# Kernel optimization log

Hardware: AMD Instinct MI355X
Metric: run time of the kernel (lower is better)

## Reference

```python
"""One inference step (1 trunk layer) of a hybrid decoder with parallel head groups.

Each layer: pre-RMSNorm -> ONE combined input projection whose columns are split into
  * mixer B: dilated sliding-window softmax attention (LongNet mixture of dilations),
    3 dilation groups (window, dilation) = (128,1), (512,4), (2048,16), 4 heads x 128 each,
    per-head QK RMS-norm, T5 relative-position bias (32 log buckets, one shared table),
    the 3 groups combined per position and head slot with weights = normalised softmax
    denominators (softmax over the groups' log-sum-exp values)
  * mixer A: chunked gMLP spatial gating, 4 channel groups x 128: u * (W_s v + b), W_s a
    causal lower-triangular 128x128 position-mixing matrix per group, chunks of 128 positions
-> concat [combined attention (512) | gMLP (512)] -> ONE output projection -> residual
-> pre-RMSNorm -> squared-ReLU MLP (4*D_MODEL) -> residual.

Inputs:
  x_prompt (BATCH, SEQ, D_MODEL), x_sample (DEC_BATCH, DEC_SEQ, D_MODEL)
  cache_kv_w{128,512,2048} (DEPTH, DEC_BATCH, 2, min(W, PAST_LEN), 4, 128): QK-normed keys
    (index 0) and values (index 1) of the last min(W, PAST_LEN) positions, per dilation group.
Outputs (tuple):
  y_prompt (BATCH, SEQ, D_MODEL), y_sample (DEC_BATCH, DEC_SEQ, D_MODEL),
  kv_w128_prompt / kv_w512_prompt / kv_w2048_prompt (DEPTH, BATCH, 2, min(W, SEQ), 4, 128):
    window buffers the prompt leaves behind,
  kv_w128_sample / kv_w512_sample / kv_w2048_sample (DEPTH, DEC_BATCH, 2, DEC_SEQ, 4, 128):
    new K/V rows of the sample tokens (to be appended to the window buffers),
  gmlp_v_sample (DEPTH, DEC_BATCH, DEC_SEQ, 512): normalised v rows of the new gMLP chunk.
"""
import math
import jax, jax.numpy as jnp
from jax import lax

D_MODEL = 2048
BATCH = 2
SEQ = 4096
DEPTH = 1
DEC_BATCH = 8
DEC_SEQ = 4
PAST_LEN = 16384

HEAD_DIM = 128
N_MIX_HEADS = D_MODEL // HEAD_DIM
GMLP_GROUPS = N_MIX_HEADS // 4
GMLP_GW = HEAD_DIM
GMLP_W = GMLP_GROUPS * GMLP_GW
DIL_WINDOWS = (128, 512, 2048)
DIL_RATES = (1, 4, 16)
N_DIL = len(DIL_WINDOWS)
H_PER = (N_MIX_HEADS - GMLP_GROUPS) // N_DIL
N_ATTN_HEADS = N_DIL * H_PER
ATTN_W = N_ATTN_HEADS * HEAD_DIM
D_IN = 3 * ATTN_W + 2 * GMLP_W
D_OUT_MIX = H_PER * HEAD_DIM + GMLP_W
CHUNK = 128
QBLK = 128
D_FF = 4 * D_MODEL
NUM_BUCKETS = 32
MAX_EXACT = NUM_BUCKETS // 2
REL_MAX_DIST = 2048
EPS = 1e-6


def rms_norm(x, g):
    xf = x.astype(jnp.float32)
    y = xf * lax.rsqrt(jnp.mean(xf * xf, axis=-1, keepdims=True) + EPS)
    return (y * g.astype(jnp.float32)).astype(x.dtype)


def t5_bucket(dist):
    is_small = dist < MAX_EXACT
    d = jnp.maximum(dist, 1).astype(jnp.float32)
    large = MAX_EXACT + (jnp.log(d / MAX_EXACT) / math.log(REL_MAX_DIST / MAX_EXACT)
                         * (NUM_BUCKETS - MAX_EXACT)).astype(jnp.int32)
    large = jnp.minimum(large, NUM_BUCKETS - 1)
    return jnp.where(is_small, dist, large)


def dilated_attn_prompt(q, k, v, bias_tab, dil, nk):
    """Causal dilated window attention over a full sequence.
    q,k,v (B,S,H,Dh); keys at distances 0, dil, ..., nk*dil. Positions are regrouped
    by residue mod dil (stride gather), giving window-nk causal attention on each
    residue subsequence, computed as banded 128-query blocks (previous + current block).
    Returns o (B,S,H,Dh) float32 and log-sum-exp (B,S,H) float32."""
    B, S, H, Dh = q.shape
    span = dil * QBLK
    Sp = -(-S // span) * span
    M = Sp // dil
    nb = M // QBLK

    def to_blocks(a):
        a = jnp.pad(a, ((0, 0), (0, Sp - S), (0, 0), (0, 0)))
        return a.reshape(B, M, dil, H, Dh).transpose(0, 2, 1, 3, 4).reshape(B, dil, nb, QBLK, H, Dh)

    def band(a):
        prev = jnp.pad(a[:, :, :-1], ((0, 0), (0, 0), (1, 0), (0, 0), (0, 0), (0, 0)))
        return jnp.concatenate([prev, a], axis=3)

    qb = to_blocks(q)
    kband = band(to_blocks(k))
    vband = band(to_blocks(v))
    i = jnp.arange(QBLK)[:, None]
    j = jnp.arange(2 * QBLK)[None, :]
    sub = i + QBLK - j
    blk = jnp.arange(nb)[:, None, None]
    valid = (sub >= 0) & (sub <= nk) & (blk * QBLK + j - QBLK >= 0)
    bias = bias_tab[t5_bucket(jnp.clip(sub, 0, nk) * dil)]
    bias = bias.astype(jnp.float32).transpose(2, 0, 1)
    s = jnp.einsum('brnqhd,brnkhd->brnhqk', qb, kband,
                   preferred_element_type=jnp.float32) * (HEAD_DIM ** -0.5) + bias
    s = jnp.where(valid[None, None, :, None], s, -jnp.inf)
    m = jnp.max(s, axis=-1, keepdims=True)
    p = jnp.exp(s - m)
    den = jnp.sum(p, axis=-1, keepdims=True)
    o = jnp.einsum('brnhqk,brnkhd->brnqhd', p / den, vband.astype(jnp.float32))
    lse = (m + jnp.log(den))[..., 0]
    o = o.reshape(B, dil, M, H, Dh).transpose(0, 2, 1, 3, 4).reshape(B, Sp, H, Dh)[:, :S]
    lse = lse.transpose(0, 1, 2, 4, 3).reshape(B, dil, M, H).transpose(0, 2, 1, 3).reshape(B, Sp, H)[:, :S]
    return o, lse


def dilated_attn_sample(q, k_new, v_new, kv_cache, bias_tab, dil, nk):
    """Dilated window attention for DEC_SEQ new tokens reading a window buffer.
    q,k_new,v_new (DB,T,H,Dh); kv_cache (DB,2,L,H,Dh) holds positions PAST_LEN-L..PAST_LEN-1."""
    L = kv_cache.shape[2]
    T = q.shape[1]
    k_all = jnp.concatenate([kv_cache[:, 0], k_new], axis=1)
    v_all = jnp.concatenate([kv_cache[:, 1], v_new], axis=1)
    steps = jnp.arange(nk + 1)
    idx = L + jnp.arange(T)[:, None] - steps[None, :] * dil
    valid = idx >= 0
    idxc = jnp.maximum(idx, 0)
    kg = k_all[:, idxc]
    vg = v_all[:, idxc]
    bias = bias_tab[t5_bucket(steps * dil)].astype(jnp.float32).T
    s = jnp.einsum('bthd,btkhd->bthk', q, kg,
                   preferred_element_type=jnp.float32) * (HEAD_DIM ** -0.5) + bias
    s = jnp.where(valid[None, :, None, :], s, -jnp.inf)
    m = jnp.max(s, axis=-1, keepdims=True)
    p = jnp.exp(s - m)
    den = jnp.sum(p, axis=-1, keepdims=True)
    o = jnp.einsum('bthk,btkhd->bthd', p / den, vg.astype(jnp.float32))
    return o, (m + jnp.log(den))[..., 0]


def spatial_gate(u, g, w_s, b_s):
    """gMLP causal chunked spatial gating: u * (W_s g + b) within 128-position chunks.
    u,g (B,S,GMLP_W); w_s (G,CHUNK,CHUNK); b_s (G,CHUNK)."""
    B, S, _ = u.shape
    c = min(S, CHUNK)
    n = S // c
    wm = w_s[:, :c, :c] * jnp.tril(jnp.ones((c, c), w_s.dtype))
    gb = g.reshape(B, n, c, GMLP_GROUPS, GMLP_GW)
    mixed = jnp.einsum('gts,bnsgd->bntgd', wm, gb) + b_s[:, :c].T[None, None, :, :, None]
    return u * mixed.reshape(B, S, GMLP_W)


def decoder_layer(x, caches, norm_mix, w_in, q_norm, k_norm, gmlp_v_norm, gmlp_w, gmlp_b,
                  w_out, norm_ffn, w_up, w_down, rel_bias):
    B, S, _ = x.shape
    h = rms_norm(x, norm_mix)
    z = h @ w_in
    q = rms_norm(z[..., :ATTN_W].reshape(B, S, N_DIL, H_PER, HEAD_DIM), q_norm)
    k = rms_norm(z[..., ATTN_W:2 * ATTN_W].reshape(B, S, N_DIL, H_PER, HEAD_DIM), k_norm)
    v = z[..., 2 * ATTN_W:3 * ATTN_W].reshape(B, S, N_DIL, H_PER, HEAD_DIM)
    u = jax.nn.gelu(z[..., 3 * ATTN_W:3 * ATTN_W + GMLP_W], approximate=False)
    g = rms_norm(jax.nn.gelu(z[..., 3 * ATTN_W + GMLP_W:], approximate=False), gmlp_v_norm)

    outs, lses, new_kv = [], [], []
    for gi in range(N_DIL):
        win, dil = DIL_WINDOWS[gi], DIL_RATES[gi]
        nk = win // dil
        bias_g = rel_bias[:, gi * H_PER:(gi + 1) * H_PER]
        qg, kg, vg = q[:, :, gi], k[:, :, gi], v[:, :, gi]
        if caches is None:
            o, lse = dilated_attn_prompt(qg, kg, vg, bias_g, dil, nk)
            keep = min(win, S)
            new_kv.append(jnp.stack([kg[:, S - keep:], vg[:, S - keep:]], axis=1))
        else:
            o, lse = dilated_attn_sample(qg, kg, vg, caches[gi], bias_g, dil, nk)
            new_kv.append(jnp.stack([kg, vg], axis=1))
        outs.append(o)
        lses.append(lse)
    alpha = jax.nn.softmax(jnp.stack(lses, axis=0), axis=0)
    attn = jnp.einsum('gbsh,gbshd->bshd', alpha, jnp.stack(outs, axis=0))
    attn = attn.reshape(B, S, H_PER * HEAD_DIM).astype(x.dtype)
    gm = spatial_gate(u, g, gmlp_w, gmlp_b)
    x = x + jnp.concatenate([attn, gm], axis=-1) @ w_out
    h2 = rms_norm(x, norm_ffn)
    x = x + jnp.square(jax.nn.relu(h2 @ w_up)) @ w_down
    return x, new_kv, g


def setup_inputs(seed: int = 0) -> dict:
    key = jax.random.key(seed)
    ks = jax.random.split(key, 20)
    f32 = jnp.float32

    def nrm(k, shape, scale):
        return jax.random.normal(k, shape, f32) * scale

    def gain(k, shape):
        return 1.0 + nrm(k, shape, 0.02)

    return {
        "x_prompt": nrm(ks[0], (BATCH, SEQ, D_MODEL), 1.0),
        "x_sample": nrm(ks[1], (DEC_BATCH, DEC_SEQ, D_MODEL), 1.0),
        "cache_kv_w128": nrm(ks[2], (DEPTH, DEC_BATCH, 2, min(DIL_WINDOWS[0], PAST_LEN), H_PER, HEAD_DIM), 1.0),
        "cache_kv_w512": nrm(ks[3], (DEPTH, DEC_BATCH, 2, min(DIL_WINDOWS[1], PAST_LEN), H_PER, HEAD_DIM), 1.0),
        "cache_kv_w2048": nrm(ks[4], (DEPTH, DEC_BATCH, 2, min(DIL_WINDOWS[2], PAST_LEN), H_PER, HEAD_DIM), 1.0),
        "norm_mix": gain(ks[5], (DEPTH, D_MODEL)),
        "w_in": nrm(ks[6], (DEPTH, D_MODEL, D_IN), D_MODEL ** -0.5),
        "q_norm": gain(ks[7], (DEPTH, HEAD_DIM)),
        "k_norm": gain(ks[8], (DEPTH, HEAD_DIM)),
        "rel_bias": nrm(ks[9], (NUM_BUCKETS, N_ATTN_HEADS), 0.5),
        "gmlp_v_norm": gain(ks[10], (DEPTH, GMLP_W)),
        "gmlp_w": nrm(ks[11], (DEPTH, GMLP_GROUPS, CHUNK, CHUNK), CHUNK ** -0.5),
        "gmlp_b": gain(ks[12], (DEPTH, GMLP_GROUPS, CHUNK)),
        "w_out": nrm(ks[13], (DEPTH, D_OUT_MIX, D_MODEL), D_OUT_MIX ** -0.5),
        "norm_ffn": gain(ks[14], (DEPTH, D_MODEL)),
        "w_up": nrm(ks[15], (DEPTH, D_MODEL, D_FF), D_MODEL ** -0.5),
        "w_down": nrm(ks[16], (DEPTH, D_FF, D_MODEL), D_FF ** -0.5),
    }


def reference(x_prompt, x_sample, cache_kv_w128, cache_kv_w512, cache_kv_w2048, norm_mix, w_in,
              q_norm, k_norm, rel_bias, gmlp_v_norm, gmlp_w, gmlp_b, w_out, norm_ffn, w_up, w_down):
    caches = (cache_kv_w128, cache_kv_w512, cache_kv_w2048)
    yp, ys = x_prompt, x_sample
    new_p = [[] for _ in range(N_DIL)]
    new_s = [[] for _ in range(N_DIL)]
    gv = []
    for l in range(DEPTH):
        params = (norm_mix[l], w_in[l], q_norm[l], k_norm[l], gmlp_v_norm[l], gmlp_w[l], gmlp_b[l],
                  w_out[l], norm_ffn[l], w_up[l], w_down[l], rel_bias)
        yp, kv_p, _ = decoder_layer(yp, None, *params)
        ys, kv_s, g_s = decoder_layer(ys, (caches[0][l], caches[1][l], caches[2][l]), *params)
        for gi in range(N_DIL):
            new_p[gi].append(kv_p[gi])
            new_s[gi].append(kv_s[gi])
        gv.append(g_s)
    kv_w128_prompt = jnp.stack(new_p[0], axis=0)
    kv_w512_prompt = jnp.stack(new_p[1], axis=0)
    kv_w2048_prompt = jnp.stack(new_p[2], axis=0)
    kv_w128_sample = jnp.stack(new_s[0], axis=0)
    kv_w512_sample = jnp.stack(new_s[1], axis=0)
    kv_w2048_sample = jnp.stack(new_s[2], axis=0)
    gmlp_v_sample = jnp.stack(gv, axis=0)
    return (yp, ys, kv_w128_prompt, kv_w512_prompt, kv_w2048_prompt,
            kv_w128_sample, kv_w512_sample, kv_w2048_sample, gmlp_v_sample)
```

## Files before the change

### kernel.hip

```cpp
#include <hip/hip_runtime.h>
#include <cstdio>
#include <cstdint>

#ifndef MK_N_LAUNCHES
#define MK_N_LAUNCHES 1
#endif
#ifndef PROBE_LO
#define PROBE_LO -1
#define PROBE_HI -1
#endif
#ifndef PROBE_SKIP
#define PROBE_SKIP 0
#endif

constexpr int DM = 2048, SEQ = 4096, NB = 2, MP = NB * SEQ  , MS = 32  , MV = MP + MS  , MPAD = 8448  ;
constexpr int DIN = 5632, DMIX = 1024, DFF = 8192;
constexpr int ZQ = 0, ZK = 1536, ZV = 3072, ZU = 4608, ZG = 5120;
constexpr float EPS = 1e-6f;
constexpr float LOG2E = 1.4426950408889634f;
constexpr float QSCALE = 0.08838834764831845f * 1.4426950408889634f;
constexpr size_t OUT_Y = 0;
constexpr size_t OUT_KVP0 = (size_t)MV * DM;
constexpr size_t OUT_KVP1 = OUT_KVP0 + 2 * 2 * 128 * 512;
constexpr size_t OUT_KVP2 = OUT_KVP1 + 2 * 2 * 512 * 512;
// ... 427 lines not shown

#define LDS_WAIT() asm volatile("s_waitcnt lgkmcnt(0)" ::: "memory")
__device__ __forceinline__ int t5_bucket(int dist) {
    if (dist < 16) return dist;
    const float v = log2f((float)dist * (1.0f / 16.0f)) * (16.0f / 7.0f);
    const int b = 16 + (int)v;
    return b > 31 ? 31 : b;
}
typedef short v4i16_t __attribute__((ext_vector_type(4)));
__device__ __forceinline__ s16x4 tr4(const LAS unsigned char* p) { return __builtin_bit_cast(s16x4, __builtin_amdgcn_ds_read_tr16_b64_v4i16((LAS v4i16_t*)p)); }
__device__ __forceinline__ int kswz(int j) { return ((j >> 1) & 12) | (j & 3); }
__device__ __forceinline__ int vswz(int j) { return (j & 3) | (((j >> 3) & 1) << 2); }

struct P0Item { const float* W; bf16_t* WT; const float* sc; int K, N, k0, n0; };
__device__ __forceinline__ void p0_load(const P0Item& q, f32x4 (&w)[8], int lane) {
    const float* p = q.W + (size_t)(q.k0 + (lane >> 3)) * q.N + q.n0 + 4 * (lane & 7);
#pragma unroll
    for (int i = 0; i < 8; ++i) w[i] = __builtin_nontemporal_load((const f32x4*)(p + (size_t)(8 * i) * q.N));
}
__device__ __forceinline__ void p0_to_lds(const P0Item& q, const f32x4 (&w)[8], LAS float* scr, int lane) {
#pragma unroll
    for (int i = 0; i < 8; ++i) { const int kk = 8 * i + (lane >> 3); f32x4 v = w[i]; if (q.sc) v = v * q.sc[q.k0 + kk];
        LAS float* d = scr + kk * 33 + 4 * (lane & 7); d[0] = v.x; d[1] = v.y; d[2] = v.z; d[3] = v.w; }
    LDS_WAIT(); asm volatile("" ::: "memory");
}
__device__ __forceinline__ void p0_from_lds(const P0Item& q, LAS float* scr, int lane) {
    const int c = lane & 7;
#pragma unroll
    for (int j = 0; j < 4; ++j) { const int n = (lane >> 3) + 8 * j; const LAS float* s = scr + (8 * c) * 33 + n;
        u32x4 o; o.x = cvt_pk_bf16(s[0 * 33], s[1 * 33]); o.y = cvt_pk_bf16(s[2 * 33], s[3 * 33]); o.z = cvt_pk_bf16(s[4 * 33], s[5 * 33]); o.w = cvt_pk_bf16(s[6 * 33], s[7 * 33]);
        *(u32x4*)(q.WT + (size_t)(q.n0 + n) * q.K + q.k0 + 8 * c) = o; }
    LDS_WAIT(); asm volatile("" ::: "memory");
}

constexpr int P0_I_IN = (DM / 64) * (DIN / 32), P0_I_OUT = (DMIX / 64) * (DM / 32), P0_I_UP = (DM / 64) * (DFF / 32), P0_I_DN = (DFF / 64) * (DM / 32);
constexpr int P0_NITEMS = P0_I_IN + P0_I_OUT + P0_I_UP + P0_I_DN;
struct P0Weights { const float *w_in, *w_out, *w_up, *w_down, *norm_ffn; bf16_t *WinT, *WoutT, *WupT, *WdnT; };
__device__ __forceinline__ P0Item p0_sel(const P0Weights& w, int it) {
    P0Item q; int r = it;
    if (r < P0_I_IN) { q.W = w.w_in; q.WT = w.WinT; q.sc = nullptr; q.K = DM; q.N = DIN; }
    else if ((r -= P0_I_IN) < P0_I_OUT) { q.W = w.w_out; q.WT = w.WoutT; q.sc = nullptr; q.K = DMIX; q.N = DM; }
    else if ((r -= P0_I_OUT) < P0_I_UP) { q.W = w.w_up; q.WT = w.WupT; q.sc = w.norm_ffn; q.K = DM; q.N = DFF; }
    else { r -= P0_I_UP; q.W = w.w_down; q.WT = w.WdnT; q.sc = nullptr; q.K = DFF; q.N = DM; }
    const int nblk = q.N / 32; q.k0 = 64 * (r / nblk); q.n0 = 32 * (r % nblk); return q;
}
struct Args {
    const float* in[17]; float* out; unsigned char* ws; int ph_lo, ph_hi, li, pad;
};

struct AttnDesc { int g, b, hh, r, blk, dil; const bf16_t* Zb; size_t kstride; };
__device__ __forceinline__ AttnDesc attn_decode(const bf16_t* Z, int item) {
    AttnDesc d; d.g = item >> 8; const int rem = item & 255; d.b = rem >> 7; d.hh = (rem >> 5) & 3; const int rb = rem & 31, sh = 2 * d.g;
    d.dil = 1 << sh; d.r = rb >> (5 - sh); d.blk = rb & ((32 >> sh) - 1);
    d.kstride = (size_t)d.dil * DIN;
    d.Zb = Z + (size_t)(d.b * SEQ + d.r) * DIN + d.g * 512 + d.hh * 128;
    return d;
}
__device__ __forceinline__ void attn_load(const AttnDesc& d, u32x4 (&kreg)[8], u32x4 (&vreg)[8], bf16x8 (&qf)[4], int tid, int lane, int wid) {
    const int n = lane & 15, fq = lane >> 4, iq = 16 * wid + n;
    const bf16_t* qsrc = d.Zb + (size_t)(128 * d.blk + iq) * d.kstride + 8 * fq;
#pragma unroll
    for (int ks = 0; ks < 4; ++ks) qf[ks] = *(const bf16x8*)(qsrc + 32 * ks);
    const int j0 = tid >> 4, c = tid & 15;
    const bf16_t* src0 = d.Zb + (size_t)((long)(128 * (d.blk - 1) + j0)) * d.kstride + c * 8;
    const size_t istep = 32 * d.kstride;
#pragma unroll
    for (int i = 0; i < 8; ++i) {
        if (d.blk > 0 || i >= 4) { const bf16_t* src = src0 + i * istep; kreg[i] = *(const u32x4*)(src + ZK); vreg[i] = *(const u32x4*)(src + ZV); }
        else { kreg[i] = (u32x4){0u, 0u, 0u, 0u}; vreg[i] = kreg[i]; }
    }
}
__device__ __forceinline__ void attn_stage(const AttnDesc& d, const u32x4 (&kreg)[8], const u32x4 (&vreg)[8], LAS unsigned char* lds, LAS unsigned char* xl, const float* relb, int tid) {
    LAS unsigned char* Kl = lds; LAS unsigned char* Vl = lds + 65536; LAS float* bl = (LAS float*)xl;
    const int j0 = tid >> 4, c = tid & 15;
    LAS unsigned char* kd = Kl + j0 * 256 + ((c ^ kswz(j0)) << 4);
    LAS unsigned char* vd = Vl + j0 * 256 + ((((c >> 1) ^ vswz(j0)) << 5) | ((c & 1) << 4));
#pragma unroll
    for (int i = 0; i < 8; ++i) { *(LAS u32x4*)(kd + i * 8192) = kreg[i]; *(LAS u32x4*)(vd + i * 8192) = vreg[i]; }
    if (tid < 192) { const int dist = tid - 32; bl[tid] = (dist >= 0 && dist <= 128) ? relb[t5_bucket(dist * d.dil) * 12 + d.g * 4 + d.hh] * LOG2E : -INFINITY; }
}
__device__ __forceinline__ void attn_compute(const AttnDesc& d, const bf16x8 (&qf)[4], LAS unsigned char* lds, LAS unsigned char* xl, bf16_t* OG, float* LSE, int lane, int wid) {
    const LAS unsigned char* Kl = lds; const LAS unsigned char* Vl = lds + 65536; const LAS float* bl = (const LAS float*)xl;
    const int n = lane & 15, fq = lane >> 4, iq = 16 * wid + n, blk = d.blk;
    const int G0 = wid >> 1;
    f32x4 sc[5][2];
#pragma unroll
    for (int gi = 0; gi < 5; ++gi) {
        const int G = G0 + gi;
        sc[gi][0] = (f32x4){0.f, 0.f, 0.f, 0.f}; sc[gi][1] = sc[gi][0];
        if (blk == 0 && G < 4) { sc[gi][0] = (f32x4){-INFINITY, -INFINITY, -INFINITY, -INFINITY}; sc[gi][1] = sc[gi][0]; }
        else {
#pragma unroll
            for (int bb = 0; bb < 2; ++bb) {
                const LAS unsigned char* kp = Kl + (32 * G + 8 * (n >> 2) + 4 * bb + (n & 3)) * 256;
#pragma unroll
                for (int ks = 0; ks < 4; ++ks) {
                    const bf16x8 kf = *(const LAS bf16x8*)(kp + (((4 * ks + fq) ^ n) << 4));
                    sc[gi][bb] = __builtin_amdgcn_mfma_f32_16x16x32_bf16(kf, qf[ks], sc[gi][bb], 0, 0, 0);
                }
            }
        }
        __builtin_amdgcn_sched_barrier(0);
    }
    float mx = -INFINITY;
    const LAS float* blp = bl + (iq + 128 + 32 - 32 * G0 - 8 * fq);
#pragma unroll
    for (int gi = 0; gi < 5; ++gi)
#pragma unroll
        for (int bb = 0; bb < 2; ++bb)
#pragma unroll
            for (int e = 0; e < 4; ++e) {
                const float s = sc[gi][bb][e] + blp[-(32 * gi + 4 * bb + e)];
                sc[gi][bb][e] = s; mx = fmaxf(mx, s);
            }
    mx = fmaxf(mx, __shfl_xor(mx, 16)); mx = fmaxf(mx, __shfl_xor(mx, 32));
    float l = 0.f;
    bf16x8 pf[5];
#pragma unroll
    for (int gi = 0; gi < 5; ++gi) {
        float p[8];
#pragma unroll
        for (int bb = 0; bb < 2; ++bb)
#pragma unroll
            for (int e = 0; e < 4; ++e) { p[4 * bb + e] = __builtin_amdgcn_exp2f(sc[gi][bb][e] - mx); l += p[4 * bb + e]; }
        u32x4 w; w.x = cvt_pk_bf16(p[0], p[1]); w.y = cvt_pk_bf16(p[2], p[3]); w.z = cvt_pk_bf16(p[4], p[5]); w.w = cvt_pk_bf16(p[6], p[7]);
        pf[gi] = __builtin_bit_cast(bf16x8, w);
    }
    l += __shfl_xor(l, 16); l += __shfl_xor(l, 32);
    f32x4 oacc[8];
#pragma unroll
    for (int db = 0; db < 8; ++db) oacc[db] = (f32x4){0.f, 0.f, 0.f, 0.f};
    const int sv = (n >> 2) | ((fq & 1) << 2);
#pragma unroll
    for (int gi = 0; gi < 5; ++gi) {
        const int G = G0 + gi;
        if (blk > 0 || G >= 4) {
            const LAS unsigned char* vp = Vl + (32 * G + 8 * fq + (n >> 2)) * 256 + 8 * (n & 3);
#pragma unroll
            for (int db = 0; db < 8; ++db) {
                const LAS unsigned char* a = vp + ((db ^ sv) << 5);
                const s16x4 lo = tr4(a), hi = tr4(a + 1024);
                const bf16x8 vf = (bf16x8){lo[0], lo[1], lo[2], lo[3], hi[0], hi[1], hi[2], hi[3]};
                oacc[db] = __builtin_amdgcn_mfma_f32_16x16x32_bf16(vf, pf[gi], oacc[db], 0, 0, 0);
            }
        }
        __builtin_amdgcn_sched_barrier(0);
    }
    const float inv = 1.0f / l;
    const size_t row = (size_t)(d.b * SEQ + d.r) + (size_t)d.dil * (128 * blk + iq);
    bf16_t* op = OG + ((size_t)d.g * MPAD + row) * 512 + d.hh * 128 + 4 * fq;
#pragma unroll
    for (int db = 0; db < 8; ++db) { u32x2 w; w.x = cvt_pk_bf16(oacc[db].x * inv, oacc[db].y * inv); w.y = cvt_pk_bf16(oacc[db].z * inv, oacc[db].w * inv); *(u32x2*)(op + 16 * db) = w; }
    if (fq == 0) LSE[((size_t)d.g * MPAD + row) * 4 + d.hh] = mx + log2f(l);
}

__device__ __forceinline__ void gate_load(const bf16_t* Z, int item, u32x4 (&greg)[4], int tid) {
    const int b = item >> 7, nc = (item >> 2) & 31, g = item & 3, row0 = b * SEQ + 128 * nc;
    const bf16_t* src0 = Z + (size_t)(row0 + (tid >> 4)) * DIN + ZG + g * 128 + (tid & 15) * 8;
#pragma unroll
    for (int i = 0; i < 4; ++i) greg[i] = *(const u32x4*)(src0 + (size_t)i * 32 * DIN);
}
__device__ __forceinline__ void gate_stage(int item, const u32x4 (&greg)[4], LAS unsigned char* lds, LAS unsigned char* xl, const float* ssqg, int tid) {
    const int b = item >> 7, nc = (item >> 2) & 31, row0 = b * SEQ + 128 * nc;
    LAS unsigned char* Gl = lds; LAS float* rl = (LAS float*)xl;
    const int j0 = tid >> 4, c = tid & 15;
    LAS unsigned char* gd = Gl + j0 * 256 + ((((c >> 1) ^ vswz(j0)) << 5) | ((c & 1) << 4));
#pragma unroll
    for (int i = 0; i < 4; ++i) *(LAS u32x4*)(gd + i * 8192) = greg[i];
    if (tid < 128) rl[tid] = __builtin_amdgcn_rsqf((ssqg[(size_t)(row0 + tid) * 2] + ssqg[(size_t)(row0 + tid) * 2 + 1]) * (1.0f / 512.0f) + EPS);
}
__device__ __forceinline__ void gate_compute(int item, LAS unsigned char* lds, LAS unsigned char* xl, const bf16_t* Z, const float* gw, const float* gb, const float* vn, bf16_t* MIX, int lane, int wid) {
    const int b = item >> 7, nc = (item >> 2) & 31, g = item & 3, row0 = b * SEQ + 128 * nc;
    const LAS unsigned char* Gl = lds; const LAS float* rl = (const LAS float*)xl;
    const int n = lane & 15, fq = lane >> 4, t = 16 * wid + n;
    f32x4 acc[8];
#pragma unroll
    for (int cb = 0; cb < 8; ++cb) acc[cb] = (f32x4){0.f, 0.f, 0.f, 0.f};
    const int sv = (n >> 2) | ((fq & 1) << 2);
#pragma unroll
    for (int ks = 0; ks < 4; ++ks) {
        if (ks <= (wid >> 1)) {
            const int s0 = 32 * ks + 8 * fq;
            const float* wp = gw + ((size_t)g * 128 + t) * 128 + s0;
            const f32x4 w0 = *(const f32x4*)wp, w1 = *(const f32x4*)(wp + 4);
            const f32x4 r0 = *(const LAS f32x4*)(rl + s0), r1 = *(const LAS f32x4*)(rl + s0 + 4);
            float wv[8] = {w0.x * r0.x, w0.y * r0.y, w0.z * r0.z, w0.w * r0.w, w1.x * r1.x, w1.y * r1.y, w1.z * r1.z, w1.w * r1.w};
#pragma unroll
            for (int e = 0; e < 8; ++e) wv[e] = (s0 + e <= t) ? wv[e] : 0.f;
            u32x4 w; w.x = cvt_pk_bf16(wv[0], wv[1]); w.y = cvt_pk_bf16(wv[2], wv[3]); w.z = cvt_pk_bf16(wv[4], wv[5]); w.w = cvt_pk_bf16(wv[6], wv[7]);
            const bf16x8 wf = __builtin_bit_cast(bf16x8, w);
            const LAS unsigned char* vp = Gl + (32 * ks + 8 * fq + (n >> 2)) * 256 + 8 * (n & 3);
#pragma unroll
            for (int cb = 0; cb < 8; ++cb) {
                const LAS unsigned char* a = vp + ((cb ^ sv) << 5);
                const s16x4 lo = tr4(a), hi = tr4(a + 1024);
                const bf16x8 gf = (bf16x8){lo[0], lo[1], lo[2], lo[3], hi[0], hi[1], hi[2], hi[3]};
                acc[cb] = __builtin_amdgcn_mfma_f32_16x16x32_bf16(gf, wf, acc[cb], 0, 0, 0);
            }
        }
    }
    const float bt = gb[g * 128 + t];
    const bf16_t* up = Z + (size_t)(row0 + t) * DIN + ZU + g * 128 + 4 * fq;
    bf16_t* mp = MIX + (size_t)(row0 + t) * DMIX + 512 + g * 128 + 4 * fq;
#pragma unroll
    for (int cb = 0; cb < 8; ++cb) {
        const f32x4 gn = *(const f32x4*)(vn + g * 128 + 16 * cb + 4 * fq);
        const u32x2 uu = *(const u32x2*)(up + 16 * cb);
        const f32x4 mixed = acc[cb] * gn + bt;
        u32x2 w; w.x = cvt_pk_bf16(bf_lo(uu.x) * mixed.x, bf_hi(uu.x) * mixed.y); w.y = cvt_pk_bf16(bf_lo(uu.y) * mixed.z, bf_hi(uu.y) * mixed.w);
        *(u32x2*)(mp + 16 * cb) = w;
    }
}

__device__ __forceinline__ void sattn_item(LAS unsigned char* xl, const bf16_t* Z, const float* cache, const float* relb, bf16_t* OG, float* LSE, int g, int rem, int tid, int lane, int wid) {
    const int db = rem >> 4, hh = (rem >> 2) & 3, t = rem & 3;
    const int sh = 2 * g, dil = 1 << sh, L = 128 << sh;
    LAS float* bl = (LAS float*)(xl + 6144);
    LAS float* red = (LAS float*)(xl + 1024);
    LAS float* ml = (LAS float*)(xl + 1024 + 4096);
    if (tid < 129) bl[tid] = relb[t5_bucket(tid * dil) * 12 + g * 4 + hh] * LOG2E;
    const int qrow = MP + db * 4 + t;
    const unsigned qq = *(const unsigned*)(Z + (size_t)qrow * DIN + g * 512 + hh * 128 + 2 * lane);
    const size_t hoff = (size_t)hh * 128 + 2 * lane;
    float k0[17], k1[17], v0[17], v1[17];
#pragma unroll
    for (int k = 0; k < 17; ++k) {
        const int s = wid + 8 * k; k0[k] = 0.f; k1[k] = 0.f; v0[k] = 0.f; v1[k] = 0.f;
        if (s <= 128) {
            const int idx = L + t - s * dil;
            if (idx >= L) { const bf16_t* zp = Z + (size_t)(MP + db * 4 + (idx - L)) * DIN + g * 512 + hoff; const unsigned kk = *(const unsigned*)(zp + ZK), vv = *(const unsigned*)(zp + ZV);
                k0[k] = bf_lo(kk); k1[k] = bf_hi(kk); v0[k] = bf_lo(vv); v1[k] = bf_hi(vv); }
            else { const float* cp = cache + ((size_t)(db * 2 + 0) * L + idx) * 512 + hoff; const f32x2 kk = __builtin_nontemporal_load((const f32x2*)cp), vv = __builtin_nontemporal_load((const f32x2*)(cp + (size_t)L * 512));
                k0[k] = kk.x; k1[k] = kk.y; v0[k] = vv.x; v1[k] = vv.y; }
        }
    }
    const float q0 = bf_lo(qq), q1 = bf_hi(qq);
    __syncthreads();
    float mys = -INFINITY;
#pragma unroll
    for (int k = 0; k < 17; ++k) {
        const int s = wid + 8 * k;
        const float dd = wave_sum(q0 * k0[k] + q1 * k1[k]);
        if (s <= 128 && lane == k) mys = dd + bl[s <= 128 ? s : 0];
    }
    const float mw = wave_max(mys);
    const float p = __builtin_amdgcn_exp2f(mys - mw);
    const float lw = wave_sum(p);
    float o0 = 0.f, o1 = 0.f;
#pragma unroll
    for (int k = 0; k < 17; ++k) { const float pk = __shfl(p, k); o0 += pk * v0[k]; o1 += pk * v1[k]; }
    red[wid * 128 + 2 * lane] = o0; red[wid * 128 + 2 * lane + 1] = o1;
    if (lane == 0) { ml[wid] = mw; ml[8 + wid] = lw; }
    __syncthreads();
    if (tid < 128) {
        float M = ml[0];
#pragma unroll
        for (int w = 1; w < 8; ++w) M = fmaxf(M, ml[w]);
        float Ls = 0.f, o = 0.f;
#pragma unroll
        for (int w = 0; w < 8; ++w) { const float f = __builtin_amdgcn_exp2f(ml[w] - M); Ls += ml[8 + w] * f; o += red[w * 128 + tid] * f; }
        o = o / Ls;
        const float on = __shfl_down(o, 1);
        if ((tid & 1) == 0) *(unsigned*)(OG + ((size_t)g * MPAD + qrow) * 512 + hh * 128 + tid) = cvt_pk_bf16(o, on);
        if (tid == 0) LSE[((size_t)g * MPAD + qrow) * 4 + hh] = M + log2f(Ls);
    }
    __syncthreads();
}

__device__ __forceinline__ void sgate_item(const bf16_t* Z, const float* ssqg, const float* gw, const float* gb, const float* vn, bf16_t* MIX, float* out, int tid) {
    const int db = tid >> 6, c0 = 8 * (tid & 63), grp = c0 >> 7;
    const f32x4 ga = *(const f32x4*)(vn + c0), gb4 = *(const f32x4*)(vn + c0 + 4);
    const float gain[8] = {ga.x, ga.y, ga.z, ga.w, gb4.x, gb4.y, gb4.z, gb4.w};
    float gn[4][8];
#pragma unroll
    for (int s = 0; s < 4; ++s) {
        const int row = MP + db * 4 + s;
        const float rinv = __builtin_amdgcn_rsqf((ssqg[(size_t)row * 2] + ssqg[(size_t)row * 2 + 1]) * (1.0f / 512.0f) + EPS);
        const u32x4 gg = *(const u32x4*)(Z + (size_t)row * DIN + ZG + c0);
#pragma unroll
        for (int j = 0; j < 4; ++j) { gn[s][2 * j] = bf_lo(gg[j]) * rinv * gain[2 * j]; gn[s][2 * j + 1] = bf_hi(gg[j]) * rinv * gain[2 * j + 1]; }
        float* op = out + OUT_GV + (size_t)(db * 4 + s) * 512 + c0;
        *(f32x4*)op = (f32x4){gn[s][0], gn[s][1], gn[s][2], gn[s][3]}; *(f32x4*)(op + 4) = (f32x4){gn[s][4], gn[s][5], gn[s][6], gn[s][7]};
    }
#pragma unroll
    for (int t = 0; t < 4; ++t) {
        const int row = MP + db * 4 + t;
        const u32x4 uu = *(const u32x4*)(Z + (size_t)row * DIN + ZU + c0);
        const float bt = gb[grp * 128 + t];
        float mixed[8];
#pragma unroll
        for (int e = 0; e < 8; ++e) mixed[e] = bt;
#pragma unroll
        for (int s = 0; s < 4; ++s) if (s <= t) { const float w = gw[((size_t)grp * 128 + t) * 128 + s];
#pragma unroll
            for (int e = 0; e < 8; ++e) mixed[e] += w * gn[s][e]; }
        u32x4 w;
#pragma unroll
        for (int j = 0; j < 4; ++j) w[j] = cvt_pk_bf16(bf_lo(uu[j]) * mixed[2 * j], bf_hi(uu[j]) * mixed[2 * j + 1]);
        *(u32x4*)(MIX + (size_t)row * DMIX + 512 + c0) = w;
    }
}

template <class F>
__device__ __forceinline__ void skinny_gemm(LAS unsigned char* lds, const bf16_t* A, const bf16_t* Bt, int K, int N, int vcu, int G, int tid, int lane, int wid, const F& f) {
    LAS float* red = (LAS float*)lds;
    const int n = lane & 15, fq = lane >> 4, kw = K / 8, kb = wid * kw;
    for (int it = vcu; it < N / 16; it += G) {
        const int n0 = 16 * it;
        f32x4 a0 = (f32x4){0.f, 0.f, 0.f, 0.f}, a1 = a0;
        const bf16_t* wp = Bt + (size_t)(n0 + n) * K + kb + 8 * fq;
        const bf16_t* ap = A + (size_t)n * K + kb + 8 * fq;
#pragma unroll 4
        for (int k = 0; k < kw; k += 32) {
            const bf16x8 wf = *(const bf16x8*)(wp + k), x0 = *(const bf16x8*)(ap + k), x1 = *(const bf16x8*)(ap + (size_t)16 * K + k);
            a0 = __builtin_amdgcn_mfma_f32_16x16x32_bf16(wf, x0, a0, 0, 0, 0);
            a1 = __builtin_amdgcn_mfma_f32_16x16x32_bf16(wf, x1, a1, 0, 0, 0);
        }
        *(LAS f32x4*)(red + ((wid * 2 + 0) * 16 + n) * 16 + 4 * fq) = a0;
        *(LAS f32x4*)(red + ((wid * 2 + 1) * 16 + n) * 16 + 4 * fq) = a1;
        __syncthreads();
        {
            const int row = tid >> 4, col = tid & 15;
            float v = 0.f;
#pragma unroll
            for (int w = 0; w < 8; ++w) v += red[((w * 2 + (row >> 4)) * 16 + (row & 15)) * 16 + col];
            f(row, n0 + col, v, it);
        }
        __syncthreads();
    }
}

constexpr int NPH = 7;
__global__ void __launch_bounds__(512, 2) hymba_fwd(Args args) {
    extern __shared__ __attribute__((aligned(16))) unsigned char lds_raw[];
    LAS unsigned char* lds = (LAS unsigned char*)lds_raw;
    LAS unsigned char* xl = lds + XL_OFF;
    volatile LAS unsigned* MISC = (volatile LAS unsigned*)(lds + MISC_OFF);
    const int tid = threadIdx.x, lane = tid & 63, wid = __builtin_amdgcn_readfirstlane(tid >> 6);
    const int G = gridDim.x, bx = blockIdx.x, vcu = (G % 8 == 0) ? (bx % 8) * (G / 8) + bx / 8 : bx;
    unsigned char* ws = args.ws;
    unsigned* ctl = (unsigned*)(ws + WS_CTL);
    const float* x_p = args.in[0]; const float* x_s = args.in[1]; const float* c128 = args.in[2]; const float* c512 = args.in[3]; const float* c2048 = args.in[4];
    const float* norm_mix = args.in[5]; const float* w_in = args.in[6]; const float* q_norm = args.in[7]; const float* k_norm = args.in[8]; const float* rel_bias = args.in[9];
    const float* v_norm = args.in[10]; const float* gmlp_w = args.in[11]; const float* gmlp_b = args.in[12]; const float* w_out = args.in[13]; const float* norm_ffn = args.in[14];
    const float* w_up = args.in[15]; const float* w_down = args.in[16];
    float* out = args.out;
    bf16_t* WinT = (bf16_t*)(ws + WS_WIN); bf16_t* WoutT = (bf16_t*)(ws + WS_WOUT); bf16_t* WupT = (bf16_t*)(ws + WS_WUP); bf16_t* WdnT = (bf16_t*)(ws + WS_WDN);
    bf16_t* H = (bf16_t*)(ws + WS_H); bf16_t* Z = (bf16_t*)(ws + WS_Z); bf16_t* OG = (bf16_t*)(ws + WS_OG); bf16_t* MIX = (bf16_t*)(ws + WS_MIX); bf16_t* ACT = (bf16_t*)(ws + WS_ACT);
    float* SSQG = (float*)(ws + WS_SSQG); float* LSE = (float*)(ws + WS_LSE); float* SSQ2 = (float*)(ws + WS_SSQ2); float* SSQ2S = (float*)(ws + WS_SSQ2S);

    const P0Weights WP{w_in, w_out, w_up, w_down, norm_ffn, WinT, WoutT, WupT, WdnT};
    for (int u = tid; u < 32; u += 512) MISC[u] = 0u;
    __syncthreads();
    XcdBarrier bar; bar.bar = ctl + CW_BAR + args.li * XCD_BAR_WORDS; bar.x = 0; bar.st = nullptr;
    if (MK_N_LAUNCHES == 1) bar = xcd_barrier_post(ctl + CW_BAR + args.li * XCD_BAR_WORDS, MISC + 8);
    const int lo = args.ph_lo, hi = args.ph_hi;
#define IN(k) (lo <= (k) && (k) < hi)
#ifndef PROBE_DBLBAR
#define PROBE_DBLBAR 0
#endif
#define SEAM(k) do { if (IN(k) && IN((k) + 1)) { xcd_barrier(bar); if (PROBE_DBLBAR) { xcd_barrier(bar); xcd_barrier(bar); } } } while (0)
    const int gw = vcu * 8 + wid, NGW = G * 8;

    if (IN(0)) {
        LAS float* scr = (LAS float*)(lds + wid * 16384);
        f32x4 wreg[8];
        if (gw < P0_I_IN) { const P0Item q0 = p0_sel(WP, gw); p0_load(q0, wreg, lane); }
        for (int it = gw; it < P0_I_IN; it += NGW) {
            const P0Item q = p0_sel(WP, it);
            p0_to_lds(q, wreg, scr, lane);
            if (it + NGW < P0_I_IN) { const P0Item qn = p0_sel(WP, it + NGW); p0_load(qn, wreg, lane); }
            p0_from_lds(q, scr, lane);
        }
        for (int row = gw; row < MPAD; row += NGW) {
            u32x2* hp = (u32x2*)(H + (size_t)row * DM);
            if (row < MV) {
                const f32x4* xr = (const f32x4*)(row < MP ? x_p + (size_t)row * DM : x_s + (size_t)(row - MP) * DM);
                f32x4 v[8]; float s = 0.f;
#pragma unroll
                for (int j = 0; j < 8; ++j) { v[j] = __builtin_nontemporal_load(xr + lane + 64 * j); s += dot4(v[j]); }
                const float rinv = __builtin_amdgcn_rsqf(wave_sum(s) * (1.0f / DM) + EPS);
#pragma unroll
                for (int j = 0; j < 8; ++j) { const f32x4 gn = ((const f32x4*)norm_mix)[lane + 64 * j]; const f32x4 o = v[j] * rinv * gn;
                    u32x2 w; w.x = cvt_pk_bf16(o.x, o.y); w.y = cvt_pk_bf16(o.z, o.w); hp[lane + 64 * j] = w; }
            } else {
#pragma unroll
                for (int j = 0; j < 8; ++j) hp[lane + 64 * j] = (u32x2){0u, 0u};
            }
        }
    }
    SEAM(0);
    if (IN(1)) {
        pg8::Gemm g{H, WinT, MPAD, DIN, DM}; pg8::StaticOrder S; S.init(MPAD, DIN, G, bx);
        pg8::EpiZ E{Z, out, q_norm, k_norm, SSQG};
        pg8::gemm_phase<pg8::EpiZ, pg8::StaticOrder, true, true>(lds, xl, g, S, E);
        __syncthreads();
        {
            LAS float* scr = (LAS float*)(lds + wid * 16384);
            const int nunits = (MPAD / 256) * (DIN / 256), n3 = nunits - 2 * G;
            const int nidle = (n3 > 0 && n3 < G) ? G - n3 : 0;
            constexpr int NDEF = P0_NITEMS - P0_I_IN, TAIL_A = 13;
            const int nearly = nidle * 8 * TAIL_A < NDEF ? nidle * 8 * TAIL_A : 0;
            f32x4 wreg[8];
            for (int pass = 0; pass < 2; ++pass) {
                int first, stride, end;
                if (pass == 0) { if (nearly == 0 || bx < n3) continue; first = ((bx - n3) * 8 + wid); stride = nidle * 8; end = nearly; }
                else { first = nearly + gw; stride = NGW; end = NDEF; }
                if (first < end) { const P0Item q0 = p0_sel(WP, P0_I_IN + first); p0_load(q0, wreg, lane); }
                for (int it = first; it < end; it += stride) {
                    const P0Item q = p0_sel(WP, P0_I_IN + it);
                    p0_to_lds(q, wreg, scr, lane);
                    if (it + stride < end) { const P0Item qn = p0_sel(WP, P0_I_IN + it + stride); p0_load(qn, wreg, lane); }
                    p0_from_lds(q, scr, lane);
                }
            }
        }
    }
    SEAM(1);
    if (IN(2)) {
        const int skip = args.pad;
        if (!(skip & 1)) for (int it = vcu * 3; it < 768; it += 3 * G)
            for (int i = 0; i < 3; ++i) {
                u32x4 kreg[8], vreg[8]; bf16x8 qf[4];
                const AttnDesc d = attn_decode(Z, it + i);
                if (!(skip & 16)) attn_load(d, kreg, vreg, qf, tid, lane, wid);
                else {
#pragma unroll
                    for (int q = 0; q < 8; ++q) { kreg[q] = (u32x4){0x3f803f80u, 0x3f803f80u, 0x3f803f80u, 0x3f803f80u}; vreg[q] = kreg[q]; }
#pragma unroll
                    for (int q = 0; q < 4; ++q) qf[q] = __builtin_bit_cast(bf16x8, kreg[0]);
                }
                if (!(skip & 64)) attn_stage(d, kreg, vreg, lds, xl, rel_bias, tid);
                __syncthreads();
                if (!(skip & 32)) attn_compute(d, qf, lds, xl, OG, LSE, lane, wid);
                __syncthreads();
            }
        if (!(skip & 2)) for (int it = vcu; it < 256; it += G) {
            u32x4 greg[4];
            gate_load(Z, it, greg, tid);
            gate_stage(it, greg, lds, xl, SSQG, tid);
            __syncthreads();
            gate_compute(it, lds, xl, Z, gmlp_w, gmlp_b, v_norm, MIX, lane, wid);
            __syncthreads();
        }
        if (!(skip & 4)) for (int it = vcu; it < 384; it += G) { const int g = it >> 7; sattn_item(xl, Z, g == 0 ? c128 : (g == 1 ? c512 : c2048), rel_bias, OG, LSE, g, it & 127, tid, lane, wid); }
        if (!(skip & 8) && vcu == G - 1) sgate_item(Z, SSQG, gmlp_w, gmlp_b, v_norm, MIX, out, tid);
    }
    SEAM(2);
    if (IN(3)) {
        for (int row = gw; row < MV; row += NGW) {
            const int hh = lane >> 4;
            const float l0 = LSE[((size_t)0 * MPAD + row) * 4 + hh], l1 = LSE[((size_t)1 * MPAD + row) * 4 + hh], l2 = LSE[((size_t)2 * MPAD + row) * 4 + hh];
            const float M = fmaxf(l0, fmaxf(l1, l2));
            float a0 = __builtin_amdgcn_exp2f(l0 - M), a1 = __builtin_amdgcn_exp2f(l1 - M), a2 = __builtin_amdgcn_exp2f(l2 - M);
            const float inv = 1.0f / (a0 + a1 + a2); a0 *= inv; a1 *= inv; a2 *= inv;
            const u32x4 o0 = *(const u32x4*)(OG + ((size_t)0 * MPAD + row) * 512 + 8 * lane), o1 = *(const u32x4*)(OG + ((size_t)1 * MPAD + row) * 512 + 8 * lane), o2 = *(const u32x4*)(OG + ((size_t)2 * MPAD + row) * 512 + 8 * lane);
            u32x4 w;
#pragma unroll
            for (int j = 0; j < 4; ++j) {
                const float lo_ = a0 * bf_lo(o0[j]) + a1 * bf_lo(o1[j]) + a2 * bf_lo(o2[j]);
                const float hi_ = a0 * bf_hi(o0[j]) + a1 * bf_hi(o1[j]) + a2 * bf_hi(o2[j]);
                w[j] = cvt_pk_bf16(lo_, hi_);
            }
            *(u32x4*)(MIX + (size_t)row * DMIX + 8 * lane) = w;
        }
    }
    SEAM(3);
    if (IN(4)) {
        pg8::Gemm g{MIX, WoutT, MP, DM, DMIX}; pg8::StaticOrder S; S.init(MP, DM, G, bx);
        pg8::EpiX1 E{x_p, out, H, SSQ2};
        pg8::gemm_phase<pg8::EpiX1, pg8::StaticOrder, false, true>(lds, xl, g, S, E);
        __syncthreads();
        skinny_gemm(lds, MIX + (size_t)MP * DMIX, WoutT, DMIX, DM, vcu, G, tid, lane, wid, [=](int row, int col, float v, int it) {
            const float x1 = x_s[(size_t)row * DM + col] + v;
            H[(size_t)(MP + row) * DM + col] = (bf16_t)(cvt_pk_bf16(x1, 0.f) & 0xffffu);
            float s = x1 * x1;
            s += __shfl_xor(s, 1); s += __shfl_xor(s, 2); s += __shfl_xor(s, 4); s += __shfl_xor(s, 8);
            if ((col & 15) == 0) SSQ2S[row * 128 + it] = s;
        });
    }
    SEAM(4);
    if (IN(5)) {
        pg8::Gemm g{H, WupT, MP, DFF, DM}; pg8::StaticOrder S; S.init(MP, DFF, G, bx);
        pg8::EpiAct E{ACT, SSQ2};
        pg8::gemm_phase<pg8::EpiAct, pg8::StaticOrder, true, true>(lds, xl, g, S, E);
        __syncthreads();
        LAS float* rs = (LAS float*)xl;
        {
            const int row = tid >> 4, part = tid & 15; float s = 0.f;
#pragma unroll
            for (int j = 0; j < 8; ++j) s += SSQ2S[row * 128 + part * 8 + j];
            s += __shfl_xor(s, 1); s += __shfl_xor(s, 2); s += __shfl_xor(s, 4); s += __shfl_xor(s, 8);
            if (part == 0) rs[row] = __builtin_amdgcn_rsqf(s * (1.0f / DM) + EPS);
        }
        __syncthreads();
        skinny_gemm(lds, H + (size_t)MP * DM, WupT, DM, DFF, vcu, G, tid, lane, wid, [=](int row, int col, float v, int) {
            float a = fmaxf(v * rs[row], 0.f); a = a * a;
            ACT[(size_t)(MP + row) * DFF + col] = (bf16_t)(cvt_pk_bf16(a, 0.f) & 0xffffu);
        });
    }
    SEAM(5);
    if (IN(6)) {
        pg8::Gemm g{ACT, WdnT, MP, DM, DFF}; pg8::StaticOrder S; S.init(MP, DM, G, bx);
        pg8::EpiY E{out, H};
        pg8::gemm_phase<pg8::EpiY, pg8::StaticOrder, false, true>(lds, xl, g, S, E);
        __syncthreads();
        skinny_gemm(lds, ACT + (size_t)MP * DFF, WdnT, DFF, DM, vcu, G, tid, lane, wid, [=](int row, int col, float v, int) {
            out[OUT_Y + (size_t)(MP + row) * DM + col] = __uint_as_float((unsigned)H[(size_t)(MP + row) * DM + col] << 16) + v;
        });
    }
#undef IN
#undef SEAM
}

extern "C" void kernel_launch(void* const* d_in, const int* in_sizes, int n_in, void* d_out, int out_size, void* d_ws, size_t ws_size, hipStream_t stream) {
    static int grid = 0;
    if (grid == 0) {
        if (n_in != 17 || in_sizes[0] != MP * DM || out_size != (int)OUT_END || ws_size < WS_END) {
            fprintf(stderr, "kernel_launch: unexpected shapes: n_in %d in0 %d out %d ws %zu (need %zu); nothing launched\n", n_in, n_in > 0 ? in_sizes[0] : -1, out_size, ws_size, (size_t)WS_END); grid = -1; return; }
        int dev = 0, cus = 0, per_cu = 0;
        if (hipGetDevice(&dev) != hipSuccess || hipDeviceGetAttribute(&cus, hipDeviceAttributeMultiprocessorCount, dev) != hipSuccess) { fprintf(stderr, "kernel_launch: device query failed\n"); grid = -1; return; }
        if (hipFuncSetAttribute((const void*)hymba_fwd, hipFuncAttributeMaxDynamicSharedMemorySize, LDS_BYTES) != hipSuccess) { fprintf(stderr, "kernel_launch: hipFuncSetAttribute failed\n"); grid = -1; return; }
        if (hipOccupancyMaxActiveBlocksPerMultiprocessor(&per_cu, (const void*)hymba_fwd, 512, LDS_BYTES) != hipSuccess || per_cu < 1)
            fprintf(stderr, "kernel_launch: note: occupancy query reports %d workgroups per CU\n", per_cu);
        (void)hipGetLastError();
        grid = cus;
    }
    if (grid < 0) return;
    if (hipMemsetAsync((char*)d_ws + WS_CTL, 0, CTL_ZERO_BYTES, stream) != hipSuccess) { fprintf(stderr, "kernel_launch: memset failed\n"); return; }
    Args a{};
    for (int i = 0; i < 17; ++i) a.in[i] = (const float*)d_in[i];
    a.out = (float*)d_out; a.ws = (unsigned char*)d_ws;
    if (PROBE_LO >= 0) {
        const int lo3[3] = {0, PROBE_LO, PROBE_HI}, hi3[3] = {PROBE_HI, PROBE_HI, NPH};
        for (int li = 0; li < 3; ++li) { a.ph_lo = lo3[li]; a.ph_hi = hi3[li]; a.li = li; a.pad = (li == 1) ? PROBE_SKIP : 0; if (a.ph_lo < a.ph_hi) hipLaunchKernelGGL(hymba_fwd, dim3(grid), dim3(512), LDS_BYTES, stream, a); }
        return;
    }
    for (int li = 0; li < MK_N_LAUNCHES; ++li) {
        if (MK_N_LAUNCHES == 1) { a.ph_lo = 0; a.ph_hi = NPH; } else { a.ph_lo = li; a.ph_hi = li + 1; }
        a.li = 0;
        hipLaunchKernelGGL(hymba_fwd, dim3(grid), dim3(512), LDS_BYTES, stream, a);
        const hipError_t le = hipPeekAtLastError();
        if (le != hipSuccess) { fprintf(stderr, "kernel_launch: launch %d failed: %s\n", li, hipGetErrorName(le)); break; }
    }
}
```

Measured before the change: 807.6 us.

## Widen skinny GEMM tiles to 32 columns and split-K the down projection with atomics

The decode-token skinny GEMM now computes 32 output columns per work item with four MFMA accumulators, so each activation fragment is reused across two weight tiles. It also gains an optional K-split: the down projection is split four ways and partial sums are accumulated into the fp32 output with atomicAdd. The residual is pre-written in the out-projection epilogue, in full fp32 rather than rounded to bf16. The aim is more work items for the 256-column GEMMs, which otherwise leave CUs idle, and better reuse of loaded data. The cost is atomic traffic, nondeterministic summation order, and a larger LDS reduction footprint.

```diff
diff --git a/kernel.hip b/kernel.hip
--- a/kernel.hip
+++ b/kernel.hip
@@ -753,29 +753,34 @@
 }
 
 template <class F>
-__device__ __forceinline__ void skinny_gemm(LAS unsigned char* lds, const bf16_t* A, const bf16_t* Bt, int K, int N, int vcu, int G, int tid, int lane, int wid, const F& f) {
+__device__ __forceinline__ void skinny_gemm(LAS unsigned char* lds, const bf16_t* A, const bf16_t* Bt, int K, int N, int KP, int vcu, int G, int tid, int lane, int wid, const F& f) {
     LAS float* red = (LAS float*)lds;
-    const int n = lane & 15, fq = lane >> 4, kw = K / 8, kb = wid * kw;
-    for (int it = vcu; it < N / 16; it += G) {
-        const int n0 = 16 * it;
-        f32x4 a0 = (f32x4){0.f, 0.f, 0.f, 0.f}, a1 = a0;
+    const int n = lane & 15, fq = lane >> 4, nblk = N / 32, nitems = nblk * KP, kpart = K / KP, kw = kpart / 8;
+    for (int it = vcu; it < nitems; it += G) {
+        const int ib = it % nblk, kp = it / nblk, n0 = 32 * ib, kb = kp * kpart + wid * kw;
+        f32x4 a00 = (f32x4){0.f, 0.f, 0.f, 0.f}, a01 = a00, a10 = a00, a11 = a00;
         const bf16_t* wp = Bt + (size_t)(n0 + n) * K + kb + 8 * fq;
         const bf16_t* ap = A + (size_t)n * K + kb + 8 * fq;
 #pragma unroll 4
         for (int k = 0; k < kw; k += 32) {
-            const bf16x8 wf = *(const bf16x8*)(wp + k), x0 = *(const bf16x8*)(ap + k), x1 = *(const bf16x8*)(ap + (size_t)16 * K + k);
-            a0 = __builtin_amdgcn_mfma_f32_16x16x32_bf16(wf, x0, a0, 0, 0, 0);
-            a1 = __builtin_amdgcn_mfma_f32_16x16x32_bf16(wf, x1, a1, 0, 0, 0);
-        }
-        *(LAS f32x4*)(red + ((wid * 2 + 0) * 16 + n) * 16 + 4 * fq) = a0;
-        *(LAS f32x4*)(red + ((wid * 2 + 1) * 16 + n) * 16 + 4 * fq) = a1;
+            const bf16x8 w0 = *(const bf16x8*)(wp + k), w1 = *(const bf16x8*)(wp + (size_t)16 * K + k), x0 = *(const bf16x8*)(ap + k), x1 = *(const bf16x8*)(ap + (size_t)16 * K + k);
+            a00 = __builtin_amdgcn_mfma_f32_16x16x32_bf16(w0, x0, a00, 0, 0, 0);
+            a01 = __builtin_amdgcn_mfma_f32_16x16x32_bf16(w0, x1, a01, 0, 0, 0);
+            a10 = __builtin_amdgcn_mfma_f32_16x16x32_bf16(w1, x0, a10, 0, 0, 0);
+            a11 = __builtin_amdgcn_mfma_f32_16x16x32_bf16(w1, x1, a11, 0, 0, 0);
+        }
+        *(LAS f32x4*)(red + (((wid * 2 + 0) * 2 + 0) * 16 + n) * 16 + 4 * fq) = a00;
+        *(LAS f32x4*)(red + (((wid * 2 + 0) * 2 + 1) * 16 + n) * 16 + 4 * fq) = a01;
+        *(LAS f32x4*)(red + (((wid * 2 + 1) * 2 + 0) * 16 + n) * 16 + 4 * fq) = a10;
+        *(LAS f32x4*)(red + (((wid * 2 + 1) * 2 + 1) * 16 + n) * 16 + 4 * fq) = a11;
         __syncthreads();
-        {
-            const int row = tid >> 4, col = tid & 15;
+#pragma unroll
+        for (int j = 0; j < 2; ++j) {
+            const int o = tid + 512 * j, row = o >> 5, col = o & 31;
             float v = 0.f;
 #pragma unroll
-            for (int w = 0; w < 8; ++w) v += red[((w * 2 + (row >> 4)) * 16 + (row & 15)) * 16 + col];
-            f(row, n0 + col, v, it);
+            for (int w = 0; w < 8; ++w) v += red[(((w * 2 + (col >> 4)) * 2 + (row >> 4)) * 16 + (row & 15)) * 16 + (col & 15)];
+            f(row, n0 + col, v, ib, kp);
         }
         __syncthreads();
     }
@@ -922,12 +927,13 @@
         pg8::EpiX1 E{x_p, out, H, SSQ2};
         pg8::gemm_phase<pg8::EpiX1, pg8::StaticOrder, false, true>(lds, xl, g, S, E);
         __syncthreads();
-        skinny_gemm(lds, MIX + (size_t)MP * DMIX, WoutT, DMIX, DM, vcu, G, tid, lane, wid, [=](int row, int col, float v, int it) {
+        skinny_gemm(lds, MIX + (size_t)MP * DMIX, WoutT, DMIX, DM, 1, vcu, G, tid, lane, wid, [=](int row, int col, float v, int ib, int) {
             const float x1 = x_s[(size_t)row * DM + col] + v;
+            out[OUT_Y + (size_t)(MP + row) * DM + col] = x1;
             H[(size_t)(MP + row) * DM + col] = (bf16_t)(cvt_pk_bf16(x1, 0.f) & 0xffffu);
             float s = x1 * x1;
-            s += __shfl_xor(s, 1); s += __shfl_xor(s, 2); s += __shfl_xor(s, 4); s += __shfl_xor(s, 8);
-            if ((col & 15) == 0) SSQ2S[row * 128 + it] = s;
+            s += __shfl_xor(s, 1); s += __shfl_xor(s, 2); s += __shfl_xor(s, 4); s += __shfl_xor(s, 8); s += __shfl_xor(s, 16);
+            if ((col & 31) == 0) SSQ2S[row * 64 + ib] = s;
         });
     }
     SEAM(4);
@@ -940,12 +946,12 @@
         {
             const int row = tid >> 4, part = tid & 15; float s = 0.f;
 #pragma unroll
-            for (int j = 0; j < 8; ++j) s += SSQ2S[row * 128 + part * 8 + j];
+            for (int j = 0; j < 4; ++j) s += SSQ2S[row * 64 + part * 4 + j];
             s += __shfl_xor(s, 1); s += __shfl_xor(s, 2); s += __shfl_xor(s, 4); s += __shfl_xor(s, 8);
             if (part == 0) rs[row] = __builtin_amdgcn_rsqf(s * (1.0f / DM) + EPS);
         }
         __syncthreads();
-        skinny_gemm(lds, H + (size_t)MP * DM, WupT, DM, DFF, vcu, G, tid, lane, wid, [=](int row, int col, float v, int) {
+        skinny_gemm(lds, H + (size_t)MP * DM, WupT, DM, DFF, 1, vcu, G, tid, lane, wid, [=](int row, int col, float v, int, int) {
             float a = fmaxf(v * rs[row], 0.f); a = a * a;
             ACT[(size_t)(MP + row) * DFF + col] = (bf16_t)(cvt_pk_bf16(a, 0.f) & 0xffffu);
         });
@@ -956,8 +962,8 @@
         pg8::EpiY E{out, H};
         pg8::gemm_phase<pg8::EpiY, pg8::StaticOrder, false, true>(lds, xl, g, S, E);
         __syncthreads();
-        skinny_gemm(lds, ACT + (size_t)MP * DFF, WdnT, DFF, DM, vcu, G, tid, lane, wid, [=](int row, int col, float v, int) {
-            out[OUT_Y + (size_t)(MP + row) * DM + col] = __uint_as_float((unsigned)H[(size_t)(MP + row) * DM + col] << 16) + v;
+        skinny_gemm(lds, ACT + (size_t)MP * DFF, WdnT, DFF, DM, 4, vcu, G, tid, lane, wid, [=](int row, int col, float v, int, int) {
+            atomicAdd(out + OUT_Y + (size_t)(MP + row) * DM + col, v);
         });
     }
 #undef IN
```

Result: no change. 793.5 us (-1.7%).
